# Optimization experiments

Measured on AMD Instinct MI355X. Metric: run time of the kernel, lower is better.

## Reference

```python
import jax, jax.numpy as jnp
from jax import lax
import numpy as np

D_MODEL = 1024
BATCH = 8
SEQ = 4096
DEPTH = 2
DEC_BATCH = 2
DEC_SEQ = 8192

GRID_W = 64
HEAD_DIM = 64
RW_HEADS = D_MODEL // 256
AT_HEADS = D_MODEL // 128
AT_KV_HEADS = AT_HEADS // 4
AT_GROUP = AT_HEADS // AT_KV_HEADS
ML_HEADS = D_MODEL // 256
RW_W = RW_HEADS * HEAD_DIM
AT_W = AT_HEADS * HEAD_DIM
AT_KV_W = AT_KV_HEADS * HEAD_DIM
ML_W = ML_HEADS * HEAD_DIM
MIX_W = RW_W + AT_W + ML_W
DECAY_LORA = 64
AAA_LORA = 64
GATE_LORA = 128
D_FF = 4 * D_MODEL
Q_BLOCK = 128
ML_CHUNK = 64
ROPE_THETA = 10000.0
NORM_EPS = 1e-6
RW_LN_EPS = 64e-5
RW_COLS = 3 * RW_W + 2 * DECAY_LORA + 2 * AAA_LORA + GATE_LORA
AT_COLS = AT_W + 2 * AT_KV_W
ML_COLS = 4 * ML_W + 4 * ML_HEADS
N_IN = RW_COLS + AT_COLS + ML_COLS


def split_cols(t, sizes):
    idx = np.cumsum(sizes)[:-1].tolist()
    return jnp.split(t, idx, axis=-1)


def rmsnorm(x, g):
    xf = x.astype(jnp.float32)
    y = xf * lax.rsqrt(jnp.mean(xf * xf, axis=-1, keepdims=True) + NORM_EPS)
    return (y * g.astype(jnp.float32)).astype(x.dtype)


def neighbours(y):
    prev = jnp.pad(y[:, :-1], ((0, 0), (1, 0), (0, 0)))
    nxt = jnp.pad(y[:, 1:], ((0, 0), (0, 1), (0, 0)))
    return prev, nxt


def flip_t(t):
    return jnp.flip(t, axis=1)


def rwkv_scan(r, w, k, v, kk, a):
    B, S, H, N = r.shape
    xs = tuple(jnp.moveaxis(t, 1, 0) for t in (r, w, k, v, kk, a))

    def step(st, inp):
        rt, wt, kt, vt, kkt, at = inp
        sa = jnp.einsum('bhij,bhj->bhi', st, -kkt)
        st = st * wt[:, :, None, :] + sa[..., None] * (kkt * at)[:, :, None, :] + vt[..., None] * kt[:, :, None, :]
        yt = jnp.einsum('bhij,bhj->bhi', st, rt)
        return st, yt

    s0 = jnp.zeros((B, H, N, N), jnp.float32)
    _, ys = lax.scan(step, s0, xs)
    return jnp.moveaxis(ys, 0, 1)


def rwkv_mixer(cols, w0, w2, a0, a2, g2, k_k, k_a, r_k, ln_w, ln_b):
    B, S, _ = cols.shape
    r, k, v, wd, ad, gd = split_cols(cols, [RW_W, RW_W, RW_W, 2 * DECAY_LORA, 2 * AAA_LORA, GATE_LORA])
    heads = lambda t: t.reshape(B, S, RW_HEADS, HEAD_DIM)
    kk = heads(k * k_k)
    kk = kk / jnp.maximum(jnp.sqrt(jnp.sum(kk * kk, axis=-1, keepdims=True)), 1e-12)
    g = jax.nn.sigmoid(gd) @ g2
    rh, vh = heads(r), heads(v)
    wkv = 0.0
    bonus = 0.0
    for d in range(2):
        wl = jnp.tanh(wd[..., d * DECAY_LORA:(d + 1) * DECAY_LORA]) @ w2[d]
        decay = jnp.exp(-jnp.exp(-jax.nn.softplus(-(w0[d] + wl)) - 0.5))
        a = jax.nn.sigmoid(a0[d] + ad[..., d * AAA_LORA:(d + 1) * AAA_LORA] @ a2[d])
        kd = heads(k * (1.0 + (a - 1.0) * k_a))
        seq_in = (rh, heads(decay), kd, vh, kk, heads(a))
        if d == 0:
            y_d = rwkv_scan(*seq_in)
        else:
            y_d = flip_t(rwkv_scan(*[flip_t(t) for t in seq_in]))
        wkv = wkv + y_d
        bonus = bonus + jnp.sum(rh * kd * r_k, axis=-1, keepdims=True) * vh
    mu = jnp.mean(wkv, axis=-1, keepdims=True)
    var = jnp.mean(jnp.square(wkv - mu), axis=-1, keepdims=True)
    y = ((wkv - mu) * lax.rsqrt(var + RW_LN_EPS)).reshape(B, S, RW_W) * ln_w + ln_b
    return (y + bonus.reshape(B, S, RW_W)) * g


def rope_tables(seq_len):
    rows = seq_len // GRID_W
    row_idx, col_idx = jnp.meshgrid(jnp.arange(rows), jnp.arange(GRID_W), indexing='ij')
    row = row_idx.reshape(-1).astype(jnp.float32)
    col = col_idx.reshape(-1).astype(jnp.float32)
    n_freq = HEAD_DIM // 4
    inv = ROPE_THETA ** (-jnp.arange(n_freq, dtype=jnp.float32) / n_freq)
    ang_r = row[:, None] * inv
    ang_c = col[:, None] * inv
    ang = jnp.concatenate([ang_r, ang_r, ang_c, ang_c], axis=-1)
    return jnp.cos(ang), jnp.sin(ang)


def rotate_halves(x):
    n_freq = HEAD_DIM // 4
    xs = x.reshape(x.shape[:-1] + (2, 2, n_freq))
    rot = jnp.stack([-xs[..., 1, :], xs[..., 0, :]], axis=-2)
    return rot.reshape(x.shape)


def attention_mixer(cols, q_norm, k_norm, cos, sin):
    B, S, _ = cols.shape
    q, k, v = split_cols(cols, [AT_W, AT_KV_W, AT_KV_W])
    q = rmsnorm(q.reshape(B, S, AT_KV_HEADS, AT_GROUP, HEAD_DIM), q_norm)
    k = rmsnorm(k.reshape(B, S, AT_KV_HEADS, HEAD_DIM), k_norm)
    v = v.reshape(B, S, AT_KV_HEADS, HEAD_DIM)
    q = q * cos[None, :, None, None, :] + rotate_halves(q) * sin[None, :, None, None, :]
    k = k * cos[None, :, None, :] + rotate_halves(k) * sin[None, :, None, :]
    q = q * (HEAD_DIM ** -0.5)
    nq = S // Q_BLOCK
    qb = q.reshape(B, nq, Q_BLOCK, AT_KV_HEADS, AT_GROUP, HEAD_DIM).transpose(1, 0, 2, 3, 4, 5)

    def one_block(q_blk):
        s = jnp.einsum('bqhgd,bkhd->bhgqk', q_blk, k)
        p = jax.nn.softmax(s.astype(jnp.float32), axis=-1)
        return jnp.einsum('bhgqk,bkhd->bqhgd', p, v)

    o = lax.map(one_block, qb)
    return o.transpose(1, 0, 2, 3, 4, 5).reshape(B, S, AT_W)


def mlstm_chunked(q, k, v, ig, lf):
    B, S, H, Dh = q.shape
    L = ML_CHUNK
    nc = S // L
    to_c = lambda t: t.reshape(B, nc, L, H, Dh).transpose(0, 3, 1, 2, 4)
    to_g = lambda t: t.reshape(B, nc, L, H).transpose(0, 3, 1, 2)
    q, k, v = to_c(q), to_c(k), to_c(v)
    ig, lf = to_g(ig), to_g(lf)
    b = jnp.cumsum(lf, axis=-1)
    bL = b[..., -1]
    g = bL[..., None] - b + ig
    mg = jnp.max(g, axis=-1)
    wgt = jnp.exp(g - mg[..., None])
    Kc = jnp.einsum('bhcl,bhcld,bhcle->bhcde', wgt, v, k)
    Nc = jnp.einsum('bhcl,bhcle->bhce', wgt, k)

    def step(carry, inp):
        C, n, m = carry
        bl, mgc, kc, ncc = inp
        m_new = jnp.maximum(bl + m, mgc)
        a1 = jnp.exp(bl + m - m_new)
        a2 = jnp.exp(mgc - m_new)
        C_new = a1[..., None, None] * C + a2[..., None, None] * kc
        n_new = a1[..., None] * n + a2[..., None] * ncc
        return (C_new, n_new, m_new), (C, n, m)

    xs = (jnp.moveaxis(bL, 2, 0), jnp.moveaxis(mg, 2, 0), jnp.moveaxis(Kc, 2, 0), jnp.moveaxis(Nc, 2, 0))
    init = (jnp.zeros((B, H, Dh, Dh), jnp.float32), jnp.zeros((B, H, Dh), jnp.float32), jnp.zeros((B, H), jnp.float32))
    _, (Cp, Np, Mp) = lax.scan(step, init, xs)
    Cp = jnp.moveaxis(Cp, 0, 2)
    Np = jnp.moveaxis(Np, 0, 2)
    Mp = jnp.moveaxis(Mp, 0, 2)
    lower = jnp.tril(jnp.ones((L, L), dtype=bool))
    Dm = jnp.where(lower, b[..., :, None] - b[..., None, :] + ig[..., None, :], -jnp.inf)
    inter = b + Mp[..., None]
    m_t = jnp.maximum(jnp.max(Dm, axis=-1), inter)
    P = jnp.exp(Dm - m_t[..., None]) * jnp.einsum('bhctd,bhcsd->bhcts', q, k)
    sc = jnp.exp(inter - m_t)
    num = jnp.einsum('bhcts,bhcsd->bhctd', P, v) + sc[..., None] * jnp.einsum('bhcde,bhcte->bhctd', Cp, q)
    den = jnp.sum(P, axis=-1) + sc * jnp.einsum('bhce,bhcte->bhct', Np, q)
    h = num / jnp.maximum(jnp.abs(den), jnp.exp(-m_t))[..., None]
    return h.transpose(0, 2, 3, 1, 4).reshape(B, S, H, Dh)


def mlstm_mixer(cols, conv_w, i_bias, f_bias, norm_w):
    B, S, _ = cols.shape
    qk, v, o, ig, fg = split_cols(cols, [2 * ML_W, ML_W, ML_W, 2 * ML_HEADS, 2 * ML_HEADS])
    prev, nxt = neighbours(qk)
    qk = jax.nn.silu(conv_w[0] * prev + conv_w[1] * qk + conv_w[2] * nxt)
    q, k = split_cols(qk, [ML_W, ML_W])
    heads = lambda t: t.reshape(B, S, ML_HEADS, HEAD_DIM)
    q, k, v = heads(q), heads(k) * (HEAD_DIM ** -0.5), heads(v)
    h = 0.0
    for d in range(2):
        ig_d = ig[..., d * ML_HEADS:(d + 1) * ML_HEADS] + i_bias[d]
        lf_d = jax.nn.log_sigmoid(fg[..., d * ML_HEADS:(d + 1) * ML_HEADS] + f_bias[d])
        if d == 0:
            h = h + mlstm_chunked(q, k, v, ig_d, lf_d)
        else:
            h = h + flip_t(mlstm_chunked(flip_t(q), flip_t(k), flip_t(v), flip_t(ig_d), flip_t(lf_d)))
    h = rmsnorm(h, norm_w.reshape(ML_HEADS, HEAD_DIM)).reshape(B, S, ML_W)
    return jax.nn.sigmoid(o) * h


def trunk(x, P):
    S = x.shape[1]
    cos, sin = rope_tables(S)
    for l in range(DEPTH):
        xin = rmsnorm(x, P['norm1_g'][l])
        proj = (xin @ P['w_in'][l]).astype(jnp.float32)
        rw, at, ml = split_cols(proj, [RW_COLS, AT_COLS, ML_COLS])
        prev, nxt = neighbours(rw)
        rw = rw + (0.5 * (prev + nxt) - rw) * P['rw_mu'][l]
        y_rw = rwkv_mixer(rw, P['rw_w0'][l], P['rw_w2'][l], P['rw_a0'][l], P['rw_a2'][l], P['rw_g2'][l],
                          P['rw_kk'][l], P['rw_ka'][l], P['rw_rk'][l], P['rw_lnw'][l], P['rw_lnb'][l])
        y_at = attention_mixer(at, P['at_qn'][l], P['at_kn'][l], cos, sin)
        y_ml = mlstm_mixer(ml, P['ml_conv'][l], P['ml_ib'][l], P['ml_fb'][l], P['ml_nw'][l])
        mix = jnp.concatenate([y_rw, y_at, y_ml], axis=-1).astype(x.dtype)
        h = x + mix @ P['w_out'][l]
        hn = rmsnorm(h, P['norm2_g'][l])
        x = h + jnp.square(jax.nn.relu(hn @ P['mlp_w1'][l])) @ P['mlp_w2'][l]
    return rmsnorm(x, P['final_g'])


def setup_inputs(seed: int = 0) -> dict:
    key = jax.random.key(seed)
    ks = jax.random.split(key, 32)
    f32 = jnp.float32
    nrm = lambda k, shape, s: jax.random.normal(k, shape, f32) * s
    gain = lambda k, shape: 1.0 + 0.02 * jax.random.normal(k, shape, f32)
    f_bias = jnp.broadcast_to(jnp.linspace(3.0, 6.0, ML_HEADS, dtype=f32), (DEPTH, 2, ML_HEADS))
    return {
        "x_prompt": jax.random.normal(ks[0], (BATCH, SEQ, D_MODEL), f32),
        "x_sample": jax.random.normal(ks[1], (DEC_BATCH, DEC_SEQ, D_MODEL), f32),
        "norm1_g": gain(ks[2], (DEPTH, D_MODEL)),
        "w_in": nrm(ks[3], (DEPTH, D_MODEL, N_IN), D_MODEL ** -0.5),
        "rw_mu": jax.random.uniform(ks[4], (DEPTH, RW_COLS), f32),
        "rw_w0": nrm(ks[5], (DEPTH, 2, RW_W), 1.0) + 0.5,
        "rw_w2": nrm(ks[6], (DEPTH, 2, DECAY_LORA, RW_W), 0.3 * DECAY_LORA ** -0.5),
        "rw_a0": nrm(ks[7], (DEPTH, 2, RW_W), 0.1),
        "rw_a2": nrm(ks[8], (DEPTH, 2, AAA_LORA, RW_W), 0.3 * AAA_LORA ** -0.5),
# ... rest of the reference not shown
```

## Files before the change

kernel.hip:

```cpp
#include <hip/hip_runtime.h>
#include <hip/hip_cooperative_groups.h>
#include <cstdio>
#include <cstdint>
namespace cg = cooperative_groups;
namespace pg8 {
#define PG8_LAS __attribute__((address_space(3)))
typedef unsigned short bf16_t;
typedef short bf16x8 __attribute__((ext_vector_type(8)));
typedef float f32x4 __attribute__((ext_vector_type(4)));
typedef unsigned u32x4 __attribute__((ext_vector_type(4)));
constexpr int BM = 256, BK = 64, HALF = 128, HTB = HALF * BK * 2  , STAGE_BYTES = 8 * HTB, NXCD = 8, WGM = 8;

__host__ __device__ __forceinline__ int lds_byte(int r, int c) { const int st = (r >> 4) * 2 + (c >> 5), rr = r & 15, cc = c & 31, ob = rr * 64 + cc * 2; return st * 1024 + (ob ^ (((ob >> 9) & 1) << 5)); }
__host__ __device__ __forceinline__ void stage_rc(int b, int& R, int& C) { const int st = b / 1024, sb = b % 1024, swz = sb ^ (((sb >> 9) & 1) << 5); R = (st >> 1) * 16 + swz / 64; C = (st & 1) * 32 + (swz % 64) / 2; }
__host__ __device__ __forceinline__ int perm32(int rho) { const int n = rho >> 4, i = rho & 15; return 8 * (i >> 2) + 4 * n + (i & 3); }

struct Unit { int pm, pn; };
struct Gemm { const bf16_t* A; const bf16_t* Bt; int M, N, K; };

struct StaticOrder {
    int nM, nN, nwg, G, c;
    __host__ __device__ void init(int M, int N, int G_, int c_) { nM = M / BM; nN = N / BM; nwg = nM * nN; G = G_; c = c_; }
    __host__ __device__ bool next(int i, Unit& u) const {
        const long L = (long)i * G + c; if (L >= nwg) return false;
// ... 348 lines not shown
    const int nk = len >> 6;
    const int wave = tid >> 6, lane = tid & 63, r32 = lane & 31, hh = lane >> 5;
    const int head = kvh * 4 + (wave >> 1);
    const int q0 = start + qt * 64 + (wave & 1) * 32;
    bf16x8 qf[4];
    { const bf16_t* qp = proj + (size_t)(q0 + r32) * NPROJ + C_AQ + head * 64 + hh * 8;
#pragma unroll
      for (int ks = 0; ks < 4; ++ks) qf[ks] = *(const bf16x8*)(qp + ks * 16); }
    f32x16 o0 = zero16(), o1 = zero16();
    float lsum = 0.f;
    f32x16 sinit;
    { float mq = fabsf(qnw[lane]), mk = fabsf(knw[lane]);
#pragma unroll
      for (int o = 32; o >= 1; o >>= 1) { mq = fmaxf(mq, __shfl_xor(mq, o)); mk = fmaxf(mk, __shfl_xor(mk, o)); }
      const float bnd = 64.f * 0.125f * 1.4426950408889634f * 1.01f * mq * mk;
#pragma unroll
      for (int i = 0; i < 16; ++i) sinit[i] = -bnd; }
    const int lrow = tid >> 3, lseg = tid & 7;
    const bf16_t* kptr = proj + (size_t)(start + lrow) * NPROJ + C_AK + kvh * 64 + lseg * 8;
    const bf16_t* vptr = vT + (size_t)(kvh * 64 + lrow) * T + start + lseg * 8;
    const int lds_off = lrow * 144 + lseg * 16;
    u32x4 kreg = *(const u32x4*)kptr, vreg = *(const u32x4*)vptr;
    *(LAS u32x4*)(lds + lds_off) = kreg; *(LAS u32x4*)(lds + 9216 + lds_off) = vreg;
    __syncthreads();
    for (int j = 0; j < nk; ++j) {
        const bool more = (j + 1 < nk);
        if (more) { kreg = *(const u32x4*)(kptr + (size_t)(j + 1) * 64 * NPROJ); vreg = *(const u32x4*)(vptr + (j + 1) * 64); }
        LAS unsigned char* Ks = lds + (j & 1) * 18432; LAS unsigned char* Vs = Ks + 9216;
        f32x16 s0 = sinit, s1 = sinit;
#pragma unroll
        for (int ks = 0; ks < 4; ++ks) {
            const bf16x8 a0 = *(const LAS bf16x8*)(Ks + r32 * 144 + (ks * 16 + hh * 8) * 2);
            const bf16x8 a1 = *(const LAS bf16x8*)(Ks + (32 + r32) * 144 + (ks * 16 + hh * 8) * 2);
            s0 = MFMA32(a0, qf[ks], s0); s1 = MFMA32(a1, qf[ks], s1);
        }
        float rs = 0.f;
#pragma unroll
        for (int i = 0; i < 16; ++i) { s0[i] = __builtin_amdgcn_exp2f(s0[i]); rs += s0[i]; }
#pragma unroll
        for (int i = 0; i < 16; ++i) { s1[i] = __builtin_amdgcn_exp2f(s1[i]); rs += s1[i]; }
        lsum += rs;
#pragma unroll
        for (int mb = 0; mb < 2; ++mb)
#pragma unroll
            for (int s = 0; s < 2; ++s) {
                u32x4 pk;
                if (mb == 0) { pk.x = cvtpk(s0[8 * s], s0[8 * s + 1]); pk.y = cvtpk(s0[8 * s + 2], s0[8 * s + 3]); pk.z = cvtpk(s0[8 * s + 4], s0[8 * s + 5]); pk.w = cvtpk(s0[8 * s + 6], s0[8 * s + 7]); }
                else         { pk.x = cvtpk(s1[8 * s], s1[8 * s + 1]); pk.y = cvtpk(s1[8 * s + 2], s1[8 * s + 3]); pk.z = cvtpk(s1[8 * s + 4], s1[8 * s + 5]); pk.w = cvtpk(s1[8 * s + 6], s1[8 * s + 7]); }
                const bf16x8 pb = __builtin_bit_cast(bf16x8, pk);
                const int keyoff = 32 * mb + 16 * s + 4 * hh;
                { const s16x4 lo = *(const LAS s16x4*)(Vs + r32 * 144 + keyoff * 2), hi = *(const LAS s16x4*)(Vs + r32 * 144 + (keyoff + 8) * 2);
                  const bf16x8 va = __builtin_shufflevector(lo, hi, 0, 1, 2, 3, 4, 5, 6, 7); o0 = MFMA32(va, pb, o0); }
                { const s16x4 lo = *(const LAS s16x4*)(Vs + (32 + r32) * 144 + keyoff * 2), hi = *(const LAS s16x4*)(Vs + (32 + r32) * 144 + (keyoff + 8) * 2);
                  const bf16x8 va = __builtin_shufflevector(lo, hi, 0, 1, 2, 3, 4, 5, 6, 7); o1 = MFMA32(va, pb, o1); }
            }
        if (more) { LAS unsigned char* Kn = lds + ((j + 1) & 1) * 18432; *(LAS u32x4*)(Kn + lds_off) = kreg; *(LAS u32x4*)(Kn + 9216 + lds_off) = vreg; }
        __syncthreads();
    }
    lsum += __shfl_xor(lsum, 32);
    const float inv = 1.f / lsum;
    bf16_t* op = mix + (size_t)(q0 + r32) * DM + 256 + head * 64;
#pragma unroll
    for (int g4 = 0; g4 < 4; ++g4) {
        u32x2 w0; w0.x = cvtpk(o0[4 * g4] * inv, o0[4 * g4 + 1] * inv); w0.y = cvtpk(o0[4 * g4 + 2] * inv, o0[4 * g4 + 3] * inv);
        *(u32x2*)(op + 8 * g4 + 4 * hh) = w0;
        u32x2 w1; w1.x = cvtpk(o1[4 * g4] * inv, o1[4 * g4 + 1] * inv); w1.y = cvtpk(o1[4 * g4 + 2] * inv, o1[4 * g4 + 3] * inv);
        *(u32x2*)(op + 32 + 8 * g4 + 4 * hh) = w1;
    }
}

constexpr int RW_BUF = 49152, RW_XR = 0, RW_XKD = 8192, RW_XV = 16384, RW_WLW = 24576, RW_ALB = 32768, RW_KKN = 40960, RW_YO = 98304, RW_XWD = 106496, RW_XAD = 111104,
              RW_W2T = 115712, RW_A2T = 124928, RW_CD = 134144, SLOT_OFF = 134400;
#define RW_BAR() asm volatile("s_waitcnt lgkmcnt(0)\n\ts_barrier" ::: "memory")
#define RW_DECODE(i_) const int t = (pt >> 4) + 16 * ((i_) / 5), c4 = (pt & 15) * 4; constexpr int gi = (i_) % 5; \
            const int col = (gi == 0) ? C_R + h * 64 + c4 : (gi == 1) ? C_K + h * 64 + c4 : (gi == 2) ? C_V + h * 64 + c4 : (gi == 3) ? C_WD + dir * 64 + c4 : C_AD + dir * 64 + c4;
#define RW_ISSUE1(chx, i_) { RW_DECODE(i_) \
            const int n = (chx) * 32 + t; const int pos = dir ? (len - 1 - n) : n; \
            const bf16_t* bp = proj + (size_t)(start + pos) * NPROJ + col; \
            rc[i_] = *(const u32x2*)bp; rp_[i_] = (u32x2){0u, 0u}; rn[i_] = (u32x2){0u, 0u}; \
            if (pos > 0) rp_[i_] = *(const u32x2*)(bp - NPROJ); \
            if (pos < len - 1) rn[i_] = *(const u32x2*)(bp + NPROJ); }
#define RW_ISSUE(chx) do { RW_ISSUE1(chx, 0) RW_ISSUE1(chx, 1) RW_ISSUE1(chx, 2) RW_ISSUE1(chx, 3) RW_ISSUE1(chx, 4) RW_ISSUE1(chx, 5) RW_ISSUE1(chx, 6) RW_ISSUE1(chx, 7) RW_ISSUE1(chx, 8) RW_ISSUE1(chx, 9) } while (0)
#define RW_CONV1(i_) { RW_DECODE(i_) \
            const f32x4 m4 = *(const f32x4*)(mu + col); \
            f32x4 x = {bflo(rc[i_].x), bfhi(rc[i_].x), bflo(rc[i_].y), bfhi(rc[i_].y)}; \
            const f32x4 pn = {bflo(rp_[i_].x) + bflo(rn[i_].x), bfhi(rp_[i_].x) + bfhi(rn[i_].x), bflo(rp_[i_].y) + bflo(rn[i_].y), bfhi(rp_[i_].y) + bfhi(rn[i_].y)}; \
            x = x + (0.5f * pn - x) * m4; \
            if (gi < 3) { LAS float* dst = (gi == 0) ? XR : (gi == 1) ? XKD : XV; *(LAS f32x4*)(dst + t * 64 + c4) = x; } \
            else if (gi == 3) { \
                _Pragma("unroll") for (int j = 0; j < 4; ++j) { const float e = __expf(2.f * x[j]); x[j] = 1.f - 2.f * frcp(e + 1.f); } \
                u32x2 w; w.x = cvtpk(x[0], x[1]); w.y = cvtpk(x[2], x[3]); *(LAS u32x2*)(XWD + t * 72 + c4) = w; } \
            else { u32x2 w; w.x = cvtpk(x[0], x[1]); w.y = cvtpk(x[2], x[3]); *(LAS u32x2*)(XAD + t * 72 + c4) = w; } }
template <int RPL> DI void rwkv_job(const KP& p, int l, int job, LAS unsigned char* lds, int tid) {
    int seq, h, dir, rpart; constexpr int nrows = 16 * RPL;
    if (RPL == 1) { seq = 8 + (job >> 5); h = (job >> 3) & 3; dir = (job >> 2) & 1; rpart = job & 3; }
    else { const int j = job - 64; seq = j >> 4; h = (j >> 2) & 3; dir = (j >> 1) & 1; rpart = j & 1; }
    int start, len; seq_info(seq, start, len);
    const bf16_t* proj = (const bf16_t*)(p.ws + WS_R);
    bf16_t* mix = (bf16_t*)(p.ws + WS_X1);
    bf16_t* yb = (bf16_t*)(p.ws + WS_YB);
    float* cdot = (float*)(p.ws + WS_CDOT);
    const float* mu = p.in[4] + l * 1152;
    const int wave = tid >> 6, lane = tid & 63, r32 = lane & 31, hh = lane >> 5;
    LAS bf16_t* XWD = (LAS bf16_t*)(lds + RW_XWD); LAS bf16_t* XAD = (LAS bf16_t*)(lds + RW_XAD);
    LAS bf16_t* W2T = (LAS bf16_t*)(lds + RW_W2T); LAS bf16_t* A2T = (LAS bf16_t*)(lds + RW_A2T);
    { const float* w2 = p.in[6] + (size_t)((l * 2 + dir) * 64) * 256 + h * 64; const float* a2 = p.in[8] + (size_t)((l * 2 + dir) * 64) * 256 + h * 64;
#pragma unroll
      for (int i = 0; i < 8; ++i) { const int idx = tid + NTHR * i; const int mm = idx >> 6, c = idx & 63; W2T[c * 72 + mm] = f2bf(w2[mm * 256 + c]); A2T[c * 72 + mm] = f2bf(a2[mm * 256 + c]); } }
    const int nch = len >> 5;
    __syncthreads();
    if (tid < 256) {
        const int rp2 = tid >> 4, sj = (tid & 15) * 4;
        f32x4 S0 = {0.f, 0.f, 0.f, 0.f}, S1 = {0.f, 0.f, 0.f, 0.f};
        RW_BAR(); RW_BAR(); RW_BAR();
        for (int ch = 0; ch < nch; ++ch) {
            LAS unsigned char* B = lds + (ch & 1) * RW_BUF;
            LAS float* XR = (LAS float*)(B + RW_XR); LAS float* XKD = (LAS float*)(B + RW_XKD); LAS float* XV = (LAS float*)(B + RW_XV);
            LAS float* WLW = (LAS float*)(B + RW_WLW); LAS float* ALB = (LAS float*)(B + RW_ALB); LAS float* KKN = (LAS float*)(B + RW_KKN);
            LAS float* YO = (LAS float*)(lds + RW_YO + (ch & 1) * 4096);
            f32x4 w4 = *(const LAS f32x4*)(WLW + sj), k4 = *(const LAS f32x4*)(KKN + sj), b4 = *(const LAS f32x4*)(ALB + sj), d4 = *(const LAS f32x4*)(XKD + sj), r4 = *(const LAS f32x4*)(XR + sj);
            f32x2 v2; if (RPL == 2) v2 = *(const LAS f32x2*)(XV + rpart * 32 + 2 * rp2); else { v2[0] = XV[rpart * 16 + rp2]; v2[1] = 0.f; }
#pragma unroll 2
            for (int t = 0; t < 32; ++t) {
                const int tn = (t < 31) ? t + 1 : 31;
                const f32x4 w4n = *(const LAS f32x4*)(WLW + tn * 64 + sj), k4n = *(const LAS f32x4*)(KKN + tn * 64 + sj), b4n = *(const LAS f32x4*)(ALB + tn * 64 + sj),
                            d4n = *(const LAS f32x4*)(XKD + tn * 64 + sj), r4n = *(const LAS f32x4*)(XR + tn * 64 + sj);
                f32x2 v2n; if (RPL == 2) v2n = *(const LAS f32x2*)(XV + tn * 64 + rpart * 32 + 2 * rp2); else { v2n[0] = XV[tn * 64 + rpart * 16 + rp2]; v2n[1] = 0.f; }
                float sa0 = S0[0] * k4[0] + S0[1] * k4[1] + S0[2] * k4[2] + S0[3] * k4[3];
                float sa1 = 0.f, y1 = 0.f;
                if (RPL == 2) sa1 = S1[0] * k4[0] + S1[1] * k4[1] + S1[2] * k4[2] + S1[3] * k4[3];
                sa0 = -red16(sa0); if (RPL == 2) sa1 = -red16(sa1);
                S0 = S0 * w4 + sa0 * b4 + v2[0] * d4;
                if (RPL == 2) S1 = S1 * w4 + sa1 * b4 + v2[1] * d4;
                float y0 = S0[0] * r4[0] + S0[1] * r4[1] + S0[2] * r4[2] + S0[3] * r4[3];
                if (RPL == 2) y1 = S1[0] * r4[0] + S1[1] * r4[1] + S1[2] * r4[2] + S1[3] * r4[3];
                y0 = red16(y0); if (RPL == 2) y1 = red16(y1);
                if ((tid & 15) == 0) { if (RPL == 2) { f32x2 yy = {y0, y1}; *(LAS f32x2*)(YO + t * 32 + 2 * rp2) = yy; } else YO[t * 32 + rp2] = y0; }
                w4 = w4n; k4 = k4n; b4 = b4n; d4 = d4n; r4 = r4n; v2 = v2n;
                if (t == 10 || t == 21) RW_BAR();
            }
            RW_BAR();
        }
    } else {
        const int ptid = tid - 256;
        const int cli = ptid & 15, cc4 = cli * 4;
        const f32x4 w0v = *(const f32x4*)(p.in[5] + (l * 2 + dir) * 256 + h * 64 + cc4);
        const f32x4 a0v = *(const f32x4*)(p.in[7] + (l * 2 + dir) * 256 + h * 64 + cc4);
        const f32x4 kkw = *(const f32x4*)(p.in[10] + l * 256 + h * 64 + cc4);
        const f32x4 kaw = *(const f32x4*)(p.in[11] + l * 256 + h * 64 + cc4);
        const f32x4 rkw = *(const f32x4*)(p.in[12] + l * 256 + h * 64 + cc4);
        u32x2 rc[10], rp_[10], rn[10];
        { int pt = ptid; RW_ISSUE(0); }
        for (int ch = -1; ch < nch; ++ch) {
            int pt = ptid; asm volatile("" : "+v"(pt));
            if (ch >= 1) {
                const int pc = ch - 1;
                LAS float* YO = (LAS float*)(lds + RW_YO + (pc & 1) * 4096); LAS float* CD = (LAS float*)(lds + RW_CD + (pc & 1) * 128);
                const int t = ptid >> 3, c4 = (ptid & 7) * 4;
                const int n = pc * 32 + t; const int pos = dir ? (len - 1 - n) : n; const int tok = start + pos;
                const f32x4 yv = *(const LAS f32x4*)(YO + t * 32 + c4);
                u32x2 w; w.x = cvtpk(yv[0], yv[1]); w.y = cvtpk(yv[2], yv[3]);
                if (c4 < nrows) { if (dir) *(u32x2*)(yb + (size_t)tok * 256 + h * 64 + rpart * nrows + c4) = w; else *(u32x2*)(mix + (size_t)tok * DM + h * 64 + rpart * nrows + c4) = w; }
                if (rpart == 0 && ptid < 32) { const int n2 = pc * 32 + ptid; const int pos2 = dir ? (len - 1 - n2) : n2; cdot[((size_t)(start + pos2) * 4 + h) * 2 + dir] = CD[ptid]; }
            }
            const int nc = ch + 1;
            const bool build = nc < nch;
            LAS unsigned char* B = lds + (nc & 1) * RW_BUF;
            LAS float* XR = (LAS float*)(B + RW_XR); LAS float* XKD = (LAS float*)(B + RW_XKD); LAS float* XV = (LAS float*)(B + RW_XV);
            LAS float* WLW = (LAS float*)(B + RW_WLW); LAS float* ALB = (LAS float*)(B + RW_ALB); LAS float* KKN = (LAS float*)(B + RW_KKN);
            LAS float* CDn = (LAS float*)(lds + RW_CD + (nc & 1) * 128);
            if (build) {
                RW_CONV1(0) RW_CONV1(1) RW_CONV1(2) RW_CONV1(3) RW_CONV1(4) RW_CONV1(5) RW_CONV1(6) RW_CONV1(7) RW_CONV1(8) RW_CONV1(9)
                if (nc + 1 < nch) RW_ISSUE(nc + 1);
            }
            RW_BAR();
            if (build) {
                const int mat = (wave - 4) >> 1, nb = (wave - 4) & 1;
                LAS bf16_t* Xs = mat ? XAD : XWD; LAS bf16_t* Ws = mat ? A2T : W2T;
                f32x16 acc = zero16();
#pragma unroll
                for (int ks = 0; ks < 4; ++ks) {
                    const bf16x8 a = *(const LAS bf16x8*)(Xs + r32 * 72 + ks * 16 + hh * 8);
                    const bf16x8 bb = *(const LAS bf16x8*)(Ws + (nb * 32 + r32) * 72 + ks * 16 + hh * 8);
                    acc = MFMA32(a, bb, acc);
                }
                LAS float* dst = mat ? ALB : WLW;
#pragma unroll
                for (int i = 0; i < 16; ++i) dst[crow(i, hh) * 64 + nb * 32 + r32] = acc[i];
            }
            RW_BAR();
            if (build) {
#pragma unroll
                for (int it = 0; it < 2; ++it) {
                    const int ct = (ptid >> 4) + 16 * it;
                    const f32x4 wl = *(const LAS f32x4*)(WLW + ct * 64 + cc4), al = *(const LAS f32x4*)(ALB + ct * 64 + cc4);
                    const f32x4 k4 = *(const LAS f32x4*)(XKD + ct * 64 + cc4), r4 = *(const LAS f32x4*)(XR + ct * 64 + cc4);
                    f32x4 w, a, kkr, kd;
                    float ssq = 0.f, cd = 0.f;
#pragma unroll
                    for (int j = 0; j < 4; ++j) {
                        const float sg = sigmoidf_(w0v[j] + wl[j]);
                        w[j] = __expf(-0.6065306597126334f * sg);
                        a[j] = sigmoidf_(a0v[j] + al[j]);
                        kkr[j] = k4[j] * kkw[j]; ssq += kkr[j] * kkr[j];
                        kd[j] = k4[j] * (1.f + (a[j] - 1.f) * kaw[j]);
                        cd += r4[j] * kd[j] * rkw[j];
                    }
                    ssq = red16(ssq); cd = red16(cd);
                    const float inv = __builtin_amdgcn_rsqf(fmaxf(ssq, 1e-24f));
                    f32x4 kkn, bv;
#pragma unroll
                    for (int j = 0; j < 4; ++j) { kkn[j] = kkr[j] * inv; bv[j] = kkn[j] * a[j]; }
                    *(LAS f32x4*)(WLW + ct * 64 + cc4) = w; *(LAS f32x4*)(ALB + ct * 64 + cc4) = bv; *(LAS f32x4*)(KKN + ct * 64 + cc4) = kkn; *(LAS f32x4*)(XKD + ct * 64 + cc4) = kd;
                    if (cli == 0) CDn[ct] = cd;
                }
            }
            RW_BAR();
        }
        {
            const int pc = nch - 1;
            LAS float* YO = (LAS float*)(lds + RW_YO + (pc & 1) * 4096); LAS float* CD = (LAS float*)(lds + RW_CD + (pc & 1) * 128);
            const int t = ptid >> 3, c4 = (ptid & 7) * 4;
            const int n = pc * 32 + t; const int pos = dir ? (len - 1 - n) : n; const int tok = start + pos;
            const f32x4 yv = *(const LAS f32x4*)(YO + t * 32 + c4);
            u32x2 w; w.x = cvtpk(yv[0], yv[1]); w.y = cvtpk(yv[2], yv[3]);
            if (c4 < nrows) { if (dir) *(u32x2*)(yb + (size_t)tok * 256 + h * 64 + rpart * nrows + c4) = w; else *(u32x2*)(mix + (size_t)tok * DM + h * 64 + rpart * nrows + c4) = w; }
            if (rpart == 0 && ptid < 32) { const int n2 = pc * 32 + ptid; const int pos2 = dir ? (len - 1 - n2) : n2; cdot[((size_t)(start + pos2) * 4 + h) * 2 + dir] = CD[ptid]; }
        }
    }
    __syncthreads();
}

constexpr int ML_QS = 0, ML_KS = 9216, ML_KT = 18432, ML_VT = 27648, ML_VWT = 36864, ML_PS = 46080, ML_CB = 55296, ML_WGT = 64512, ML_RR = 64768, ML_MROW = 65024,
              ML_SC = 65280, ML_EMT = 65536, ML_DENI = 65792, ML_NS = 66048, ML_A12 = 66304;
// ... 82 lines not shown
                VWT[(e8 + 2 * j) * 72 + ll] = (bf16_t)(pw & 0xffffu); VWT[(e8 + 2 * j + 1) * 72 + ll] = (bf16_t)(pw >> 16);
            }
        }
        __syncthreads();
        if (wave < 4) {
            const int tb = wave >> 1, sb = wave & 1;
            f32x16 acc = zero16();
#pragma unroll
            for (int ks = 0; ks < 4; ++ks) {
                const bf16x8 a = *(const LAS bf16x8*)(Qs + (tb * 32 + r32) * 72 + ks * 16 + hh * 8);
                const bf16x8 b = *(const LAS bf16x8*)(Ks + (sb * 32 + r32) * 72 + ks * 16 + hh * 8);
                acc = MFMA32(a, b, acc);
            }
            const int s = sb * 32 + r32; const float rs_ = RR[s];
#pragma unroll
            for (int i = 0; i < 16; ++i) { const int t = tb * 32 + crow(i, hh); const float pvv = (s <= t) ? __expf(rs_ - MROW[t]) * acc[i] : 0.f; Ps[t * 72 + s] = f2bf(pvv); }
        } else {
            const int db = (wave - 4) >> 1, eb = (wave - 4) & 1;
            f32x16 kc = zero16();
#pragma unroll
            for (int ks = 0; ks < 4; ++ks) {
                const bf16x8 a = *(const LAS bf16x8*)(VWT + (db * 32 + r32) * 72 + ks * 16 + hh * 8);
                const bf16x8 b = *(const LAS bf16x8*)(KT + (eb * 32 + r32) * 72 + ks * 16 + hh * 8);
                kc = MFMA32(a, b, kc);
            }
            const float a1 = A12[0], a2 = A12[1];
#pragma unroll
            for (int i = 0; i < 16; ++i) Creg[i] = a1 * Creg[i] + a2 * kc[i];
        }
        __syncthreads();
        f32x16 acc = zero16();
        float ncv = 0.f;
        if (wave < 4) {
            const int tb = wave >> 1, db = wave & 1;
#pragma unroll
            for (int ks = 0; ks < 4; ++ks) {
                const bf16x8 a = *(const LAS bf16x8*)(Qs + (tb * 32 + r32) * 72 + ks * 16 + hh * 8);
                const bf16x8 b = *(const LAS bf16x8*)(CB + (db * 32 + r32) * 72 + ks * 16 + hh * 8);
                acc = MFMA32(a, b, acc);
            }
#pragma unroll
            for (int i = 0; i < 16; ++i) acc[i] *= SC[tb * 32 + crow(i, hh)];
#pragma unroll
            for (int ks = 0; ks < 4; ++ks) {
                const bf16x8 a = *(const LAS bf16x8*)(Ps + (tb * 32 + r32) * 72 + ks * 16 + hh * 8);
                const bf16x8 b = *(const LAS bf16x8*)(VT + (db * 32 + r32) * 72 + ks * 16 + hh * 8);
                acc = MFMA32(a, b, acc);
            }
        } else if (wave == 4) {
            float rsum = 0.f, qn = 0.f;
            for (int e = 0; e < 64; ++e) { rsum += bf2f(Ps[lane * 72 + e]); qn += bf2f(Qs[lane * 72 + e]) * NS[e]; }
            const float den = rsum + SC[lane] * qn;
            DENI[lane] = 1.f / fmaxf(fabsf(den), EMT[lane]);
        } else if (wave == 5) {
            for (int s = 0; s < 64; ++s) ncv += WGT[s] * bf2f(KT[lane * 72 + s]);
        }
        __syncthreads();
        if (wave < 4) {
            const int tb = wave >> 1, db = wave & 1;
#pragma unroll
            for (int i = 0; i < 16; ++i) {
                const int t = tb * 32 + crow(i, hh); const int n = ch * 64 + t; const int pos = dir ? (len - 1 - n) : n; const int tok = start + pos;
                const bf16_t o = f2bf(acc[i] * DENI[t]);
                if (dir) hbp[(size_t)tok * 256 + hm * 64 + db * 32 + r32] = o; else mix[(size_t)tok * DM + 768 + hm * 64 + db * 32 + r32] = o;
            }
        } else {
            const int db = (wave - 4) >> 1, eb = (wave - 4) & 1;
#pragma unroll
            for (int i = 0; i < 16; ++i) CB[(db * 32 + crow(i, hh)) * 72 + eb * 32 + r32] = f2bf(Creg[i]);
            if (wave == 5) NS[lane] = A12[0] * NS[lane] + A12[1] * ncv;
        }
        __syncthreads();
    }
}

DI void mixers_phase(const KP& p, int l, int cidx, LAS unsigned char* lds, int tid, int G, int bid) {
    unsigned* cnt = (unsigned*)(p.ws + WS_CNT) + cidx;
    LAS int* slot = (LAS int*)(lds + SLOT_OFF);
    for (;;) {
        if (tid == 0) *slot = (int)atomicAdd(cnt, 1u);
        __syncthreads();
        const int item = *slot;
        __syncthreads();
        if (item >= 272 + 1536) break;
        int kind, jb;
        if (item < 64) { kind = 0; jb = item; } else if (item < 80) { kind = 1; jb = item - 64; } else if (item < 208) { kind = 3; jb = item - 80 + 64; }
        else if (item < 272) { kind = 1; jb = item - 208 + 16; } else { kind = 2; jb = item - 272; }
        int t2 = tid; asm volatile("" : "+v"(t2));
#ifndef REP_R
#define REP_R 1
#endif
#ifndef REP_M
#define REP_M 1
#endif
#ifndef REP_T
#define REP_T 1
#endif
        if (kind == 0) { rwkv_job<1>(p, l, jb, lds, t2); }
        else if (kind == 3) { rwkv_job<2>(p, l, jb, lds, t2); }
        else if (kind == 1) { for (int rep = 0; rep < REP_M; ++rep) { mlstm_job(p, l, jb, lds, t2); __syncthreads(); } }
        else { for (int rep = 0; rep < REP_T; ++rep) { attn_unit(p, l, jb, lds, t2); __syncthreads(); } }
        __syncthreads();
    }
}

constexpr int PO_G2T = 0, PO_AS = 69632, PO_GO = 87040;
DI void post_phase(const KP& p, int l, LAS unsigned char* lds, int tid, int G, int bid) {
    const bf16_t* proj = (const bf16_t*)(p.ws + WS_R);
    bf16_t* mix = (bf16_t*)(p.ws + WS_X1);
    const bf16_t* yb = (const bf16_t*)(p.ws + WS_YB);
    const bf16_t* hbp = (const bf16_t*)(p.ws + WS_HBP);
    const float* cdot = (const float*)(p.ws + WS_CDOT);
    const float* mu = p.in[4] + l * 1152;
    const float* lnw = p.in[13] + l * 256; const float* lnb = p.in[14] + l * 256; const float* nw = p.in[20] + l * 256;
    LAS bf16_t* G2T = (LAS bf16_t*)(lds + PO_G2T); LAS bf16_t* AS = (LAS bf16_t*)(lds + PO_AS); LAS bf16_t* GO = (LAS bf16_t*)(lds + PO_GO);
    const int wave = tid >> 6, lane = tid & 63, r32 = lane & 31, hh = lane >> 5;
    { const float* g2 = p.in[9] + (size_t)l * 128 * 256;
      for (int i = 0; i < 64; ++i) { const int idx = tid + NTHR * i; const int mm = idx >> 8, c = idx & 255; G2T[c * 136 + mm] = f2bf(g2[idx]); } }
    __syncthreads();
    for (int unit = bid; unit < T / 64; unit += G) {
        const int tok0 = unit * 64;
        int len; const int st = tok_seq_start(tok0, len);
#pragma unroll
        for (int i = 0; i < 4; ++i) {
            const int q = tid + NTHR * i; const int t = q >> 5, c4 = (q & 31) * 4; const int tok = tok0 + t; const int pos = tok - st;
            const bf16_t* bp = proj + (size_t)tok * NPROJ + C_GD + c4;
            const u32x2 cu = *(const u32x2*)bp; u32x2 pv = {0u, 0u}, nv = {0u, 0u};
            if (pos > 0) pv = *(const u32x2*)(bp - NPROJ);
            if (pos < len - 1) nv = *(const u32x2*)(bp + NPROJ);
            const f32x4 m4 = *(const f32x4*)(mu + C_GD + c4);
            float x[4] = {bflo(cu.x), bfhi(cu.x), bflo(cu.y), bfhi(cu.y)};
            const float pn[4] = {bflo(pv.x) + bflo(nv.x), bfhi(pv.x) + bfhi(nv.x), bflo(pv.y) + bflo(nv.y), bfhi(pv.y) + bfhi(nv.y)};
#pragma unroll
            for (int j = 0; j < 4; ++j) x[j] = sigmoidf_(x[j] + (0.5f * pn[j] - x[j]) * m4[j]);
            u32x2 w; w.x = cvtpk(x[0], x[1]); w.y = cvtpk(x[2], x[3]); *(LAS u32x2*)(AS + t * 136 + c4) = w;
        }
        __syncthreads();
        {
            const int hd = wave & 3, tb = wave >> 2;
            f32x16 a0 = zero16(), a1 = zero16();
#pragma unroll
            for (int ks = 0; ks < 8; ++ks) {
                const bf16x8 a = *(const LAS bf16x8*)(AS + (tb * 32 + r32) * 136 + ks * 16 + hh * 8);
                const bf16x8 b0 = *(const LAS bf16x8*)(G2T + (hd * 64 + r32) * 136 + ks * 16 + hh * 8);
                const bf16x8 b1 = *(const LAS bf16x8*)(G2T + (hd * 64 + 32 + r32) * 136 + ks * 16 + hh * 8);
                a0 = MFMA32(a, b0, a0); a1 = MFMA32(a, b1, a1);
            }
#pragma unroll
            for (int i = 0; i < 16; ++i) { const int t = tb * 32 + crow(i, hh); GO[t * 264 + hd * 64 + r32] = f2bf(a0[i]); GO[t * 264 + hd * 64 + 32 + r32] = f2bf(a1[i]); }
        }
        __syncthreads();
#pragma unroll 1
        for (int it = 0; it < 8; ++it) {
            const int task = tid + NTHR * it; const int grp = task >> 4, li = task & 15; const int t = grp >> 2, hd = grp & 3; const int c4 = li * 4;
            const int tok = tok0 + t; const int pos = tok - st;
            {
                const u32x2 yf = *(const u32x2*)(mix + (size_t)tok * DM + hd * 64 + c4), ybv = *(const u32x2*)(yb + (size_t)tok * 256 + hd * 64 + c4);
                float x[4] = {bflo(yf.x) + bflo(ybv.x), bfhi(yf.x) + bfhi(ybv.x), bflo(yf.y) + bflo(ybv.y), bfhi(yf.y) + bfhi(ybv.y)};
                const float mean = red16(x[0] + x[1] + x[2] + x[3]) * (1.f / 64.f);
                float vs = 0.f;
#pragma unroll
                for (int j = 0; j < 4; ++j) { x[j] -= mean; vs += x[j] * x[j]; }
                const float rstd = rsqrtf(red16(vs) * (1.f / 64.f) + 64e-5f);
                const bf16_t* bp = proj + (size_t)tok * NPROJ + C_V + hd * 64 + c4;
                const u32x2 cu = *(const u32x2*)bp; u32x2 pv = {0u, 0u}, nv = {0u, 0u};
                if (pos > 0) pv = *(const u32x2*)(bp - NPROJ);
                if (pos < len - 1) nv = *(const u32x2*)(bp + NPROJ);
                const f32x4 m4 = *(const f32x4*)(mu + C_V + hd * 64 + c4);
                float v[4] = {bflo(cu.x), bfhi(cu.x), bflo(cu.y), bfhi(cu.y)};
                const float pn[4] = {bflo(pv.x) + bflo(nv.x), bfhi(pv.x) + bfhi(nv.x), bflo(pv.y) + bflo(nv.y), bfhi(pv.y) + bfhi(nv.y)};
                const f32x2 cdv = *(const f32x2*)(cdot + ((size_t)tok * 4 + hd) * 2);
                const float cds = cdv.x + cdv.y;
                const f32x4 lw = *(const f32x4*)(lnw + hd * 64 + c4), lb = *(const f32x4*)(lnb + hd * 64 + c4);
                const u32x2 gv = *(const LAS u32x2*)(GO + t * 264 + hd * 64 + c4);
                const float g[4] = {bflo(gv.x), bfhi(gv.x), bflo(gv.y), bfhi(gv.y)};
                float o[4];
#pragma unroll
                for (int j = 0; j < 4; ++j) { const float vsft = v[j] + (0.5f * pn[j] - v[j]) * m4[j]; o[j] = (x[j] * rstd * lw[j] + lb[j] + cds * vsft) * g[j]; }
                u32x2 w; w.x = cvtpk(o[0], o[1]); w.y = cvtpk(o[2], o[3]); *(u32x2*)(mix + (size_t)tok * DM + hd * 64 + c4) = w;
            }
            {
                const u32x2 hf = *(const u32x2*)(mix + (size_t)tok * DM + 768 + hd * 64 + c4), hb = *(const u32x2*)(hbp + (size_t)tok * 256 + hd * 64 + c4);
                const float x[4] = {bflo(hf.x) + bflo(hb.x), bfhi(hf.x) + bfhi(hb.x), bflo(hf.y) + bflo(hb.y), bfhi(hf.y) + bfhi(hb.y)};
                const float ms = red16(x[0] * x[0] + x[1] * x[1] + x[2] * x[2] + x[3] * x[3]) * (1.f / 64.f);
                const float rinv = rsqrtf(ms + 1e-6f);
                const u32x2 ov = *(const u32x2*)(proj + (size_t)tok * NPROJ + C_MO + hd * 64 + c4);
                const float og[4] = {bflo(ov.x), bfhi(ov.x), bflo(ov.y), bfhi(ov.y)};
                const f32x4 nwv = *(const f32x4*)(nw + hd * 64 + c4);
                float o[4];
#pragma unroll
                for (int j = 0; j < 4; ++j) o[j] = sigmoidf_(og[j]) * x[j] * rinv * nwv[j];
                u32x2 w; w.x = cvtpk(o[0], o[1]); w.y = cvtpk(o[2], o[3]); *(u32x2*)(mix + (size_t)tok * DM + 768 + hd * 64 + c4) = w;
            }
        }
        __syncthreads();
    }
}

DI void final_phase(const KP& p, int tid, int G, int bid) {
    const float* ss = (const float*)(p.ws + WS_SS) + 4 * T;
    const float* g = p.in[25];
    for (size_t i = (size_t)bid * NTHR + tid; i < (size_t)T * 256; i += (size_t)G * NTHR) {
        const int row = (int)(i >> 8), c = (int)(i & 255) * 4;
        const float rs = rsqrtf(ss[row] * (1.f / 1024.f) + 1e-6f);
        f32x4 v = *(const f32x4*)(p.out + i * 4); const f32x4 gv = *(const f32x4*)(g + c);
        v[0] *= rs * gv[0]; v[1] *= rs * gv[1]; v[2] *= rs * gv[2]; v[3] *= rs * gv[3];
        *(f32x4*)(p.out + i * 4) = v;
    }
}

__global__ void __launch_bounds__(NTHR, 2) fwd_kernel(KP p) {
    extern __shared__ __attribute__((aligned(16))) unsigned char lds_raw[];
    LAS unsigned char* lds = (LAS unsigned char*)lds_raw;
    cg::grid_group grid = cg::this_grid();
    int tid = threadIdx.x; const int G = gridDim.x, bid = blockIdx.x;
#define LAUNDER() asm volatile("" : "+v"(tid))
    float* ss = (float*)(p.ws + WS_SS);
    bf16_t* X1 = (bf16_t*)(p.ws + WS_X1);
    bf16_t* PROJ = (bf16_t*)(p.ws + WS_R);
    bf16_t* HB = (bf16_t*)(p.ws + WS_R);
    bf16_t* HID = (bf16_t*)(p.ws + WS_HID);

        LAUNDER();
    p0_phase(p, lds, tid, G, bid);
    grid.sync();
    for (int l = 0; l < 2; ++l) {
        {
            pg8::Gemm g{X1, (const bf16_t*)(p.ws + WS_WIN) + (size_t)l * NPROJ * 1024, T, NPROJ, 1024}; pg8::StaticOrder S; S.init(T, NPROJ, G, bid);
            EpiProj E{PROJ, ss + (2 * l) * T};
            pg8::gemm_phase<EpiProj, pg8::StaticOrder, true, true>(lds, g, S, E);
#ifdef PROBE_P1X2
            grid.sync();
            pg8::gemm_phase<EpiProj, pg8::StaticOrder, true, true>(lds, g, S, E);
#endif
        }
        grid.sync();
        LAUNDER();
        prep_phase(p, l, lds, tid, G, bid);
        grid.sync();
        LAUNDER();
        mixers_phase(p, l, l, lds, tid, G, bid);
#ifdef PROBE_MIX2
        grid.sync(); LAUNDER();
        mixers_phase(p, l, l + 2, lds, tid, G, bid);
#endif
        grid.sync();
        LAUNDER();
        post_phase(p, l, lds, tid, G, bid);
        grid.sync();
        {
            pg8::Gemm g{X1, (const bf16_t*)(p.ws + WS_WOUT) + (size_t)l * 1024 * 1024, T, DM, 1024}; pg8::StaticOrder S; S.init(T, DM, G, bid);
            EpiRes<true, true> E{p.out, HB, ss + (2 * l + 1) * T};
            pg8::gemm_phase<EpiRes<true, true>, pg8::StaticOrder, true, true>(lds, g, S, E);
        }
        grid.sync();
        for (int hf = 0; hf < 2; ++hf) {
            {
                pg8::Gemm g{HB, (const bf16_t*)(p.ws + WS_W1) + (size_t)l * 4096 * 1024 + (size_t)hf * HFF * 1024, T, HFF, 1024}; pg8::StaticOrder S; S.init(T, HFF, G, bid);
                EpiRelu2 E{HID, ss + (2 * l + 1) * T};
                pg8::gemm_phase<EpiRelu2, pg8::StaticOrder, true, true>(lds, g, S, E);
            }
            grid.sync();
            {
                pg8::Gemm g{HID, (const bf16_t*)(p.ws + WS_W2) + (size_t)l * 2 * 1024 * 2048 + (size_t)hf * 1024 * 2048, T, DM, HFF}; pg8::StaticOrder S; S.init(T, DM, G, bid);
                if (hf == 0) { EpiRes<false, false> E{p.out, nullptr, nullptr}; pg8::gemm_phase<EpiRes<false, false>, pg8::StaticOrder, true, true>(lds, g, S, E); }
                else { EpiRes<true, true> E{p.out, X1, ss + (2 * l + 2) * T}; pg8::gemm_phase<EpiRes<true, true>, pg8::StaticOrder, true, true>(lds, g, S, E); }
            }
            grid.sync();
        }
    }
        LAUNDER();
    final_phase(p, tid, G, bid);
}

extern "C" void kernel_launch(void* const* d_in, const int* in_sizes, int n_in, void* d_out, int out_size, void* d_ws, size_t ws_size, hipStream_t stream) {
    static int grid_blocks = 0;
    if (grid_blocks == 0) {
        if (n_in != 26 || out_size != T * DM || ws_size < WS_END) { fprintf(stderr, "kernel_launch: unexpected shapes (n_in %d out %d ws %zu)\n", n_in, out_size, ws_size); grid_blocks = -1; return; }
        int dev = 0, cus = 0, per_cu = 0;
        hipGetDevice(&dev);
        hipDeviceGetAttribute(&cus, hipDeviceAttributeMultiprocessorCount, dev);
        hipFuncSetAttribute((const void*)fwd_kernel, hipFuncAttributeMaxDynamicSharedMemorySize, LDS_BYTES);
        hipOccupancyMaxActiveBlocksPerMultiprocessor(&per_cu, (const void*)fwd_kernel, NTHR, LDS_BYTES);
        if (per_cu < 1) per_cu = 1;
        grid_blocks = cus * per_cu;
        (void)hipGetLastError();
    }
    if (grid_blocks < 0) return;
    KP p{};
    for (int i = 0; i < 26; ++i) p.in[i] = (const float*)d_in[i];
    p.out = (float*)d_out; p.ws = (unsigned char*)d_ws;
    void* args[] = {&p};
    hipError_t e = hipLaunchCooperativeKernel((const void*)fwd_kernel, dim3(grid_blocks), dim3(NTHR), args, LDS_BYTES, stream);
    if (e != hipSuccess) fprintf(stderr, "cooperative launch failed: %s (grid %d)\n", hipGetErrorString(e), grid_blocks);
}
```

Baseline: 7.209 ms.

## Unify RWKV scan jobs to 32 rows with 8-lane state split

Replaces the two RWKV job variants (16 rows for decode seqs, 32 rows via paired states for prompt seqs) with a single 32-row variant where each thread holds 8 state columns and reductions span 8 lanes instead of 16. The decode sequences now get 32 jobs instead of 64, and the work-queue item mapping is updated accordingly. The mu token-shift coefficients are hoisted into registers once per job instead of being reloaded per conversion, and the intra-chunk barrier points are moved. Fewer, larger decode jobs may lengthen the critical path for the long decode sequences, and the change also adds probe-only ifdef blocks.

```diff
diff --git a/kernel.hip b/kernel.hip
--- a/kernel.hip
+++ b/kernel.hip
@@ -454,7 +454,7 @@
             if (pos < len - 1) rn[i_] = *(const u32x2*)(bp + NPROJ); }
 #define RW_ISSUE(chx) do { RW_ISSUE1(chx, 0) RW_ISSUE1(chx, 1) RW_ISSUE1(chx, 2) RW_ISSUE1(chx, 3) RW_ISSUE1(chx, 4) RW_ISSUE1(chx, 5) RW_ISSUE1(chx, 6) RW_ISSUE1(chx, 7) RW_ISSUE1(chx, 8) RW_ISSUE1(chx, 9) } while (0)
 #define RW_CONV1(i_) { RW_DECODE(i_) \
-            const f32x4 m4 = *(const f32x4*)(mu + col); \
+            const f32x4 m4 = mureg[gi]; \
             f32x4 x = {bflo(rc[i_].x), bfhi(rc[i_].x), bflo(rc[i_].y), bfhi(rc[i_].y)}; \
             const f32x4 pn = {bflo(rp_[i_].x) + bflo(rn[i_].x), bfhi(rp_[i_].x) + bfhi(rn[i_].x), bflo(rp_[i_].y) + bflo(rn[i_].y), bfhi(rp_[i_].y) + bfhi(rn[i_].y)}; \
             x = x + (0.5f * pn - x) * m4; \
@@ -463,10 +463,9 @@
                 _Pragma("unroll") for (int j = 0; j < 4; ++j) { const float e = __expf(2.f * x[j]); x[j] = 1.f - 2.f * frcp(e + 1.f); } \
                 u32x2 w; w.x = cvtpk(x[0], x[1]); w.y = cvtpk(x[2], x[3]); *(LAS u32x2*)(XWD + t * 72 + c4) = w; } \
             else { u32x2 w; w.x = cvtpk(x[0], x[1]); w.y = cvtpk(x[2], x[3]); *(LAS u32x2*)(XAD + t * 72 + c4) = w; } }
-template <int RPL> DI void rwkv_job(const KP& p, int l, int job, LAS unsigned char* lds, int tid) {
-    int seq, h, dir, rpart; constexpr int nrows = 16 * RPL;
-    if (RPL == 1) { seq = 8 + (job >> 5); h = (job >> 3) & 3; dir = (job >> 2) & 1; rpart = job & 3; }
-    else { const int j = job - 64; seq = j >> 4; h = (j >> 2) & 3; dir = (j >> 1) & 1; rpart = j & 1; }
+DI void rwkv_job(const KP& p, int l, int job, LAS unsigned char* lds, int tid) {
+    int seq, h, dir, rpart; constexpr int nrows = 32;
+    { int j = job; if (j < 32) { seq = 8 + (j >> 4); } else { j -= 32; seq = j >> 4; } h = (j >> 2) & 3; dir = (j >> 1) & 1; rpart = j & 1; }
     int start, len; seq_info(seq, start, len);
     const bf16_t* proj = (const bf16_t*)(p.ws + WS_R);
     bf16_t* mix = (bf16_t*)(p.ws + WS_X1);
@@ -482,34 +481,35 @@
     const int nch = len >> 5;
     __syncthreads();
     if (tid < 256) {
-        const int rp2 = tid >> 4, sj = (tid & 15) * 4;
-        f32x4 S0 = {0.f, 0.f, 0.f, 0.f}, S1 = {0.f, 0.f, 0.f, 0.f};
+        const int srow = tid >> 3, sj = (tid & 7) * 8;
+        f32x4 Sa = {0.f, 0.f, 0.f, 0.f}, Sb = {0.f, 0.f, 0.f, 0.f};
         RW_BAR(); RW_BAR(); RW_BAR();
+#define RW_LD(dst, arr, tt) const f32x4 dst##a = *(const LAS f32x4*)((arr) + (tt) * 64 + sj), dst##b = *(const LAS f32x4*)((arr) + (tt) * 64 + sj + 4)
         for (int ch = 0; ch < nch; ++ch) {
             LAS unsigned char* B = lds + (ch & 1) * RW_BUF;
             LAS float* XR = (LAS float*)(B + RW_XR); LAS float* XKD = (LAS float*)(B + RW_XKD); LAS float* XV = (LAS float*)(B + RW_XV);
             LAS float* WLW = (LAS float*)(B + RW_WLW); LAS float* ALB = (LAS float*)(B + RW_ALB); LAS float* KKN = (LAS float*)(B + RW_KKN);
             LAS float* YO = (LAS float*)(lds + RW_YO + (ch & 1) * 4096);
-            f32x4 w4 = *(const LAS f32x4*)(WLW + sj), k4 = *(const LAS f32x4*)(KKN + sj), b4 = *(const LAS f32x4*)(ALB + sj), d4 = *(const LAS f32x4*)(XKD + sj), r4 = *(const LAS f32x4*)(XR + sj);
-            f32x2 v2; if (RPL == 2) v2 = *(const LAS f32x2*)(XV + rpart * 32 + 2 * rp2); else { v2[0] = XV[rpart * 16 + rp2]; v2[1] = 0.f; }
+            f32x4 wa = *(const LAS f32x4*)(WLW + sj), wb = *(const LAS f32x4*)(WLW + sj + 4), ka = *(const LAS f32x4*)(KKN + sj), kb = *(const LAS f32x4*)(KKN + sj + 4);
+            f32x4 ba = *(const LAS f32x4*)(ALB + sj), bb = *(const LAS f32x4*)(ALB + sj + 4), da = *(const LAS f32x4*)(XKD + sj), db = *(const LAS f32x4*)(XKD + sj + 4);
+            f32x4 ra = *(const LAS f32x4*)(XR + sj), rb = *(const LAS f32x4*)(XR + sj + 4);
+            float v = XV[rpart * 32 + srow];
 #pragma unroll 2
             for (int t = 0; t < 32; ++t) {
                 const int tn = (t < 31) ? t + 1 : 31;
-                const f32x4 w4n = *(const LAS f32x4*)(WLW + tn * 64 + sj), k4n = *(const LAS f32x4*)(KKN + tn * 64 + sj), b4n = *(const LAS f32x4*)(ALB + tn * 64 + sj),
-                            d4n = *(const LAS f32x4*)(XKD + tn * 64 + sj), r4n = *(const LAS f32x4*)(XR + tn * 64 + sj);
-                f32x2 v2n; if (RPL == 2) v2n = *(const LAS f32x2*)(XV + tn * 64 + rpart * 32 + 2 * rp2); else { v2n[0] = XV[tn * 64 + rpart * 16 + rp2]; v2n[1] = 0.f; }
-                float sa0 = S0[0] * k4[0] + S0[1] * k4[1] + S0[2] * k4[2] + S0[3] * k4[3];
-                float sa1 = 0.f, y1 = 0.f;
-                if (RPL == 2) sa1 = S1[0] * k4[0] + S1[1] * k4[1] + S1[2] * k4[2] + S1[3] * k4[3];
-                sa0 = -red16(sa0); if (RPL == 2) sa1 = -red16(sa1);
-                S0 = S0 * w4 + sa0 * b4 + v2[0] * d4;
-                if (RPL == 2) S1 = S1 * w4 + sa1 * b4 + v2[1] * d4;
-                float y0 = S0[0] * r4[0] + S0[1] * r4[1] + S0[2] * r4[2] + S0[3] * r4[3];
-                if (RPL == 2) y1 = S1[0] * r4[0] + S1[1] * r4[1] + S1[2] * r4[2] + S1[3] * r4[3];
-                y0 = red16(y0); if (RPL == 2) y1 = red16(y1);
-                if ((tid & 15) == 0) { if (RPL == 2) { f32x2 yy = {y0, y1}; *(LAS f32x2*)(YO + t * 32 + 2 * rp2) = yy; } else YO[t * 32 + rp2] = y0; }
-                w4 = w4n; k4 = k4n; b4 = b4n; d4 = d4n; r4 = r4n; v2 = v2n;
-                if (t == 10 || t == 21) RW_BAR();
+                RW_LD(wn, WLW, tn); RW_LD(kn, KKN, tn); RW_LD(bn, ALB, tn); RW_LD(dn, XKD, tn); RW_LD(rn_, XR, tn);
+                const float vn = XV[tn * 64 + rpart * 32 + srow];
+                const f32x4 pa = Sa * ka + Sb * kb;
+                float sa = (pa[0] + pa[1]) + (pa[2] + pa[3]);
+                sa = -red8(sa);
+                Sa = Sa * wa + sa * ba + v * da;
+                Sb = Sb * wb + sa * bb + v * db;
+                const f32x4 py = Sa * ra + Sb * rb;
+                float y = (py[0] + py[1]) + (py[2] + py[3]);
+                y = red8(y);
+                if ((tid & 7) == 0) YO[t * 32 + srow] = y;
+                wa = wna; wb = wnb; ka = kna; kb = knb; ba = bna; bb = bnb; da = dna; db = dnb; ra = rn_a; rb = rn_b; v = vn;
+                if (t == 19 || t == 23) RW_BAR();
             }
             RW_BAR();
         }
@@ -522,6 +522,10 @@
         const f32x4 kaw = *(const f32x4*)(p.in[11] + l * 256 + h * 64 + cc4);
         const f32x4 rkw = *(const f32x4*)(p.in[12] + l * 256 + h * 64 + cc4);
         u32x2 rc[10], rp_[10], rn[10];
+        f32x4 mureg[5];
+        { const int c4 = (ptid & 15) * 4;
+          mureg[0] = *(const f32x4*)(mu + C_R + h * 64 + c4); mureg[1] = *(const f32x4*)(mu + C_K + h * 64 + c4); mureg[2] = *(const f32x4*)(mu + C_V + h * 64 + c4);
+          mureg[3] = *(const f32x4*)(mu + C_WD + dir * 64 + c4); mureg[4] = *(const f32x4*)(mu + C_AD + dir * 64 + c4); }
         { int pt = ptid; RW_ISSUE(0); }
         for (int ch = -1; ch < nch; ++ch) {
             int pt = ptid; asm volatile("" : "+v"(pt));
@@ -770,10 +774,10 @@
         __syncthreads();
         const int item = *slot;
         __syncthreads();
-        if (item >= 272 + 1536) break;
+        if (item >= 240 + 1536) break;
         int kind, jb;
-        if (item < 64) { kind = 0; jb = item; } else if (item < 80) { kind = 1; jb = item - 64; } else if (item < 208) { kind = 3; jb = item - 80 + 64; }
-        else if (item < 272) { kind = 1; jb = item - 208 + 16; } else { kind = 2; jb = item - 272; }
+        if (item < 32) { kind = 0; jb = item; } else if (item < 48) { kind = 1; jb = item - 32; } else if (item < 176) { kind = 0; jb = item - 48 + 32; }
+        else if (item < 240) { kind = 1; jb = item - 176 + 16; } else { kind = 2; jb = item - 240; }
         int t2 = tid; asm volatile("" : "+v"(t2));
 #ifndef REP_R
 #define REP_R 1
@@ -784,8 +788,7 @@
 #ifndef REP_T
 #define REP_T 1
 #endif
-        if (kind == 0) { rwkv_job<1>(p, l, jb, lds, t2); }
-        else if (kind == 3) { rwkv_job<2>(p, l, jb, lds, t2); }
+        if (kind == 0) { rwkv_job(p, l, jb, lds, t2); }
         else if (kind == 1) { for (int rep = 0; rep < REP_M; ++rep) { mlstm_job(p, l, jb, lds, t2); __syncthreads(); } }
         else { for (int rep = 0; rep < REP_T; ++rep) { attn_unit(p, l, jb, lds, t2); __syncthreads(); } }
         __syncthreads();
@@ -912,6 +915,13 @@
         LAUNDER();
     p0_phase(p, lds, tid, G, bid);
     grid.sync();
+#ifdef PROBE_P0X2
+    LAUNDER(); p0_phase(p, lds, tid, G, bid);
+    grid.sync();
+#endif
+#ifdef PROBE_SYNC10
+    for (int i = 0; i < 10; ++i) grid.sync();
+#endif
     for (int l = 0; l < 2; ++l) {
         {
             pg8::Gemm g{X1, (const bf16_t*)(p.ws + WS_WIN) + (size_t)l * NPROJ * 1024, T, NPROJ, 1024}; pg8::StaticOrder S; S.init(T, NPROJ, G, bid);
```

New measurement: 6.962 ms. 3.4% less time.
